# Performance work log

Measured on AMD Instinct MI355X. Metric: run time of the kernel, lower is better.

The kernel has to match this reference:

```python
import math
import jax
import jax.numpy as jnp
from jax import lax
import numpy as np

D_MODEL = 1024
BATCH = 2
SEQ = 8192
DEPTH = 2

N_META = 16
BLOCK = 128
META_PAD = BLOCK - N_META
ROPE_THETA = 10000.0
LN_EPS = 1e-5
NEG = -1e30

DA_HEADS = 4
DA_DIM = 64
WB_HEADS = 8
WB_KV = 2
WB_DIM = 64
WINDOW = 128
MC_HEADS = 4
MC_QK = 128
MC_V = 128
CONV_W = 3
N_BRANCH = 3
BRANCH_W = 512
N_GROUPS = 4
EXP_PER_GROUP = 8
N_EXPERTS = N_GROUPS * EXP_PER_GROUP
TOP_K = 2
D_EXPERT = 512

A_Q = DA_HEADS * 2 * DA_DIM
A_K = DA_HEADS * 2 * DA_DIM
A_V = DA_HEADS * 2 * DA_DIM
B_Q = WB_HEADS * WB_DIM
B_K = WB_KV * WB_DIM
B_V = WB_KV * WB_DIM
C_Q = MC_HEADS * MC_QK
C_K = MC_HEADS * MC_QK
C_V = MC_HEADS * MC_V
C_O = MC_HEADS * MC_V
C_G = 4 * MC_HEADS
GATE_W = N_BRANCH * D_MODEL
SPLITS = (A_Q, A_K, A_V, B_Q, B_K, B_V, C_Q, C_K, C_V, C_O, C_G, GATE_W)
D_IN = sum(SPLITS)


F32 = jnp.float32


def layer_norm(x, g, b):
    x32 = x.astype(F32)
    mu = x32.mean(-1, keepdims=True)
    var = jnp.square(x32 - mu).mean(-1, keepdims=True)
    return ((x32 - mu) * lax.rsqrt(var + LN_EPS) * g.astype(F32) + b.astype(F32)).astype(x.dtype)


def rope_tables(length, dim):
    pos = jnp.arange(length, dtype=F32)
    inv = 1.0 / (ROPE_THETA ** (jnp.arange(0, dim, 2, dtype=F32) / dim))
    ang = pos[:, None] * inv[None, :]
    return jnp.cos(ang), jnp.sin(ang)


def apply_rope(x, cos, sin):
    shape = (cos.shape[0],) + (1,) * (x.ndim - 3) + (cos.shape[1],)
    c = cos.reshape(shape).astype(x.dtype)
    s = sin.reshape(shape).astype(x.dtype)
    x1, x2 = jnp.split(x, 2, axis=-1)
    return jnp.concatenate([x1 * c - x2 * s, x2 * c + x1 * s], axis=-1)


def pad_front(x, n, value=0.0):
    return jnp.pad(x, [(0, 0), (n, 0)] + [(0, 0)] * (x.ndim - 2), constant_values=value)


def diff_attention(q, k, v, lam, lam_init, norm_g):
    bsz, length = q.shape[:2]
    qp = pad_front(q, META_PAD)
    nb = qp.shape[1] // BLOCK
    qb = qp.reshape(bsz, nb, BLOCK, DA_HEADS, 2, DA_DIM).transpose(1, 0, 2, 3, 4, 5)
    scale = DA_DIM ** -0.5

    def one_block(qblk):
        s = jnp.einsum('bqhcd,bkhcd->bhcqk', qblk, k).astype(F32) * scale
        p = jax.nn.softmax(s, axis=-1)
        a = p[:, :, 0] - lam * p[:, :, 1]
        return jnp.einsum('bhqk,bkhe->bqhe', a.astype(v.dtype), v)

    o = lax.map(one_block, qb)
    o = o.transpose(1, 0, 2, 3, 4).reshape(bsz, nb * BLOCK, DA_HEADS, 2 * DA_DIM)[:, META_PAD:]
    o32 = o.astype(F32)
    o32 = o32 * lax.rsqrt(jnp.mean(jnp.square(o32), -1, keepdims=True) + LN_EPS) * norm_g.astype(F32) * (1.0 - lam_init)
    return o32.astype(v.dtype).reshape(bsz, length, A_V)


def windowed_gqa(q, k, v, sink):
    bsz, length = q.shape[:2]
    lp = length + META_PAD
    nb = lp // BLOCK
    grp = WB_HEADS // WB_KV
    qb = pad_front(q, META_PAD).reshape(bsz, nb, BLOCK, WB_KV, grp, WB_DIM)
    k_meta, v_meta = k[:, :N_META], v[:, :N_META]

    def band(t):
        tp = jnp.pad(t, [(0, 0), (META_PAD + BLOCK, BLOCK), (0, 0), (0, 0)])
        tp = tp.reshape(bsz, nb + 2, BLOCK, WB_KV, WB_DIM)
        return jnp.concatenate([tp[:, :-2], tp[:, 1:-1], tp[:, 2:]], axis=2)

    kb, vb = band(k), band(v)
    scale = WB_DIM ** -0.5
    s_band = jnp.einsum('bnqkgd,bnskd->bnkgqs', qb, kb).astype(F32) * scale
    s_meta = jnp.einsum('bnqkgd,bmkd->bnkgqm', qb, k_meta).astype(F32) * scale
    qidx = jnp.arange(nb)[:, None] * BLOCK + jnp.arange(BLOCK)[None, :]
    kidx = (jnp.arange(nb)[:, None] - 1) * BLOCK + jnp.arange(3 * BLOCK)[None, :]
    valid = ((kidx[:, None, :] >= BLOCK) & (kidx[:, None, :] < lp)
             & (jnp.abs(qidx[:, :, None] - kidx[:, None, :]) <= WINDOW))
    s_band = jnp.where(valid[None, :, None, None], s_band, NEG)
    s_sink = jnp.broadcast_to(sink.astype(F32).reshape(1, 1, WB_KV, grp, 1, 1), s_meta.shape[:-1] + (1,))
    p = jax.nn.softmax(jnp.concatenate([s_band, s_meta, s_sink], axis=-1), axis=-1)
    p_band = p[..., :3 * BLOCK].astype(v.dtype)
    p_meta = p[..., 3 * BLOCK:3 * BLOCK + N_META].astype(v.dtype)
    o = (jnp.einsum('bnkgqs,bnskd->bnqkgd', p_band, vb)
         + jnp.einsum('bnkgqm,bmkd->bnqkgd', p_meta, v_meta))
    return o.reshape(bsz, lp, B_Q)[:, META_PAD:]


def mlstm_direction(q, k, v, li, lf):
    bsz, lp, heads, dk = q.shape
    dv = v.shape[-1]
    nch = lp // BLOCK

    def chunks(t):
        return jnp.moveaxis(t.reshape((bsz, nch, BLOCK, heads) + t.shape[3:]), 3, 1)

    qc, kc, vc, lic, lfc = chunks(q), chunks(k), chunks(v), chunks(li), chunks(lf)
    b = jnp.cumsum(lfc, axis=-1)
    g = b[..., -1]
    a = g[..., None] - b + lic
    tril = jnp.tril(jnp.ones((BLOCK, BLOCK), dtype=bool))
    dmat = jnp.where(tril, b[..., :, None] - b[..., None, :] + lic[..., None, :], NEG)

    def step(carry, inp):
        c_st, n_st, m_st = carry
        k_i, v_i, a_i, g_i = inp
        m_new = jnp.maximum(g_i + m_st, a_i.max(-1))
        decay = jnp.exp(g_i + m_st - m_new)
        w = jnp.exp(a_i - m_new[..., None])
        c_new = decay[..., None, None] * c_st + jnp.einsum('bhc,bhcd,bhce->bhde', w, k_i, v_i)
        n_new = decay[..., None] * n_st + jnp.einsum('bhc,bhcd->bhd', w, k_i)
        return (c_new, n_new, m_new), (c_st, n_st, m_st)

    init = (jnp.zeros((bsz, heads, dk, dv), F32), jnp.zeros((bsz, heads, dk), F32), jnp.zeros((bsz, heads), F32))
    xs = (jnp.moveaxis(kc, 2, 0), jnp.moveaxis(vc, 2, 0), jnp.moveaxis(a, 2, 0), jnp.moveaxis(g, 2, 0))
    _, (c_prev, n_prev, m_prev) = lax.scan(step, init, xs)
    c_prev = jnp.moveaxis(c_prev, 0, 2)
    n_prev = jnp.moveaxis(n_prev, 0, 2)
    m_prev = jnp.moveaxis(m_prev, 0, 2)
    inter_log = b + m_prev[..., None]
    m_t = jnp.maximum(inter_log, dmat.max(-1))
    inter = jnp.exp(inter_log - m_t)
    s = jnp.einsum('bhncd,bhnsd->bhncs', qc, kc) * jnp.exp(dmat - m_t[..., None])
    num = inter[..., None] * jnp.einsum('bhncd,bhnde->bhnce', qc, c_prev) + jnp.einsum('bhncs,bhnse->bhnce', s, vc)
    den = inter * jnp.einsum('bhncd,bhnd->bhnc', qc, n_prev) + s.sum(-1)
    h = num / jnp.maximum(jnp.abs(den), jnp.exp(-m_t))[..., None]
    return jnp.moveaxis(h, 1, 3).reshape(bsz, lp, heads, dv)


def mlstm_mixer(cq, ck, cv, co, cg, conv_w, conv_b, gate_b, norm_g):
    bsz, length, _ = cq.shape
    qk = jnp.concatenate([cq, ck], axis=-1)
    qk = lax.conv_general_dilated(qk, conv_w[:, None, :].astype(qk.dtype), (1,), [(CONV_W // 2, CONV_W // 2)],
                                  dimension_numbers=('NWC', 'WIO', 'NWC'), feature_group_count=C_Q + C_K)
    qk = jax.nn.silu(qk + conv_b.astype(qk.dtype)).astype(F32)
    q = qk[..., :C_Q].reshape(bsz, length, MC_HEADS, MC_QK)
    k = qk[..., C_Q:].reshape(bsz, length, MC_HEADS, MC_QK) * (MC_QK ** -0.5)
    v = cv.astype(F32).reshape(bsz, length, MC_HEADS, MC_V)
    gates = (cg.astype(F32) + gate_b.astype(F32)).reshape(bsz, length, 4, MC_HEADS)
    li_f = gates[:, :, 0]
    lf_f = jax.nn.log_sigmoid(gates[:, :, 1])
    li_b = gates[:, :, 2]
    lf_b = jax.nn.log_sigmoid(gates[:, :, 3])
    qp, kp, vp = pad_front(q, META_PAD), pad_front(k, META_PAD), pad_front(v, META_PAD)
    h_f = mlstm_direction(qp, kp, vp, pad_front(li_f, META_PAD, NEG), pad_front(lf_f, META_PAD))

    def flip(t):
        return jnp.flip(t, axis=1)

    h_b = flip(mlstm_direction(flip(qp), flip(kp), flip(vp),
                               flip(pad_front(li_b, META_PAD, NEG)), flip(pad_front(lf_b, META_PAD))))
    h = h_f[:, META_PAD:] + h_b[:, META_PAD:]
    mu = h.mean(-1, keepdims=True)
    var = jnp.square(h - mu).mean(-1, keepdims=True)
    hn = (h - mu) * lax.rsqrt(var + LN_EPS) * norm_g.astype(F32).reshape(MC_HEADS, MC_V)
    return (hn.reshape(bsz, length, C_V) * jax.nn.sigmoid(co.astype(F32))).astype(cq.dtype)


def token_mixer(h, cos, sin, lam_init, w_in, conv_w, conv_b, gate_b, lam_q1, lam_k1, lam_q2, lam_k2,
                diff_g, sink, mlstm_g, w_branch, w_out):
    bsz, length, _ = h.shape
    z = h @ w_in
    cuts = np.cumsum(SPLITS)[:-1].tolist()
    aq, ak, av, bq, bk, bv, cq, ck, cv, co, cg, gz = jnp.split(z, cuts, axis=-1)
    qa = apply_rope(aq.reshape(bsz, length, DA_HEADS, 2, DA_DIM), cos, sin)
    ka = apply_rope(ak.reshape(bsz, length, DA_HEADS, 2, DA_DIM), cos, sin)
    va = av.reshape(bsz, length, DA_HEADS, 2 * DA_DIM)
    lam = (jnp.exp(jnp.sum(lam_q1.astype(F32) * lam_k1.astype(F32)))
           - jnp.exp(jnp.sum(lam_q2.astype(F32) * lam_k2.astype(F32))) + lam_init)
    out_a = diff_attention(qa, ka, va, lam, lam_init, diff_g)
    qb = apply_rope(bq.reshape(bsz, length, WB_HEADS, WB_DIM), cos, sin)
    kb = apply_rope(bk.reshape(bsz, length, WB_KV, WB_DIM), cos, sin)
    vb = bv.reshape(bsz, length, WB_KV, WB_DIM)
    out_b = windowed_gqa(qb, kb, vb, sink)
    out_c = mlstm_mixer(cq, ck, cv, co, cg, conv_w, conv_b, gate_b, mlstm_g)
    gates = jax.nn.sigmoid(gz.reshape(bsz, length, N_BRANCH, D_MODEL))
    merged = (gates[:, :, 0] * (out_a @ w_branch[0])
              + gates[:, :, 1] * (out_b @ w_branch[1])
              + gates[:, :, 2] * (out_c @ w_branch[2]))
    return merged @ w_out


def hier_moe(h, w_rg, b_rg, w_re, b_re, w_gate, w_up, w_down):
    bsz, length, dm = h.shape
    n_tok = bsz * length
    xf = h.reshape(n_tok, dm)
    g_logits = (xf @ w_rg).astype(F32) + b_rg.astype(F32)
    g_prob = jax.nn.softmax(g_logits, axis=-1)
    g_sel = jnp.argmax(g_logits, axis=-1)
    p_grp = jnp.max(g_prob, axis=-1)
    e_logits = ((xf @ w_re).astype(F32) + b_re.astype(F32)).reshape(n_tok, N_GROUPS, EXP_PER_GROUP)
    e_logits = e_logits[jnp.arange(n_tok), g_sel]
    top_v, top_i = lax.top_k(e_logits, TOP_K)
    w_tok = jax.nn.softmax(top_v, axis=-1) * p_grp[:, None]
    expert = g_sel[:, None].astype(jnp.int32) * EXP_PER_GROUP + top_i.astype(jnp.int32)
    n_assign = n_tok * TOP_K
    n_blocks = -(-(n_assign + N_EXPERTS * (BLOCK - 1)) // BLOCK)
# ... rest of the reference not shown
```

## Files before the change

### kernel.hip

```cpp
#include <hip/hip_runtime.h>
#include <stdint.h>

#define DI __device__ __forceinline__
typedef unsigned short bf16_t;
typedef __attribute__((ext_vector_type(8))) short bf16x8;
typedef __attribute__((ext_vector_type(16))) float f32x16;
typedef __attribute__((ext_vector_type(2))) float f32x2;
typedef __attribute__((ext_vector_type(4))) float f32x4;
typedef __attribute__((ext_vector_type(4))) unsigned u32x4;
typedef __attribute__((ext_vector_type(2))) unsigned u32x2;
typedef __attribute__((ext_vector_type(2))) __bf16 bf16x2v;
#define MFMA32(a, b, c) __builtin_amdgcn_mfma_f32_32x32x16_bf16((a), (b), (c), 0, 0, 0)

constexpr int NB = 2, SEQ = 8192, NMETA = 16, L = 8208, T = NB * L, TP = 16512, D = 1024;
constexpr int DIN = 7440, DINP = 7680;
constexpr int LPAD = 8320, NCH = 65, MPAD = 112, LK = 8256;
constexpr int NEXP = 32, CAP = 2 * T, HROWS = 2 * T + NEXP * 256;
constexpr int NT = 256;
constexpr int CSTR = 64;
constexpr float LN_EPS = 1e-5f;
constexpr float NEGF = -1e30f;
constexpr int SMEM_TQ = 65536 + 4096 + 64;
constexpr float ALPHA = 1.41421356237309515f;
constexpr float QSCALE = 0.125f * 1.44269504088896341f;
// ... 902 lines not shown
      if (part && ((((t - t0) * 2 + kb) & 3) != w)) continue;
      bf16x8 pf[2][2];
      _Pragma("unroll") for (int c = 0; c < 2; ++c) {
        f32x16 s;
        _Pragma("unroll") for (int r = 0; r < 16; ++r) s[r] = -m[c];
        const int krow = kb * 32 + kswap(lr);
        const char* kp = st + c * 8192 + krow * 128;
        _Pragma("unroll") for (int ks = 0; ks < 4; ++ks) s = MFMA32(*(const bf16x8*)(kp + (((2 * ks + lh) ^ swz(krow)) << 4)), qf[c][ks], s);
        if (t == NTILE - 1) {
          _Pragma("unroll") for (int r = 0; r < 16; ++r) if (t * 64 + kb * 32 + keyoff(r, lh) >= L) s[r] = -3.0e38f;
        }
        float mx = s[0];
        _Pragma("unroll") for (int r = 1; r < 16; ++r) mx = fmaxf(mx, s[r]);
        if (__any(mx > DA_THR)) {
          asm volatile("; rare: move the softmax reference" ::: "memory");
          const float dlt = fmaxf(xmax32(mx), 0.f);
          const float al = fexp2(-dlt);
          m[c] += dlt; ls[c] *= al;
          _Pragma("unroll") for (int d = 0; d < 4; ++d) _Pragma("unroll") for (int r = 0; r < 16; ++r) O[c][d][r] *= al;
          _Pragma("unroll") for (int r = 0; r < 16; ++r) s[r] -= dlt;
        }
        float rsum = 0.f;
        _Pragma("unroll") for (int r = 0; r < 16; ++r) { const float pv = fexp2(s[r]); s[r] = pv; rsum += pv; }
        ls[c] += rsum;
        pf[c][0] = packfrag(s, 0); pf[c][1] = packfrag(s, 1);
      }
      _Pragma("unroll") for (int d = 0; d < 4; ++d) {
        const int vrow = 32 * d + lr;
        const char* vp = st + 16384 + vrow * 128;
        const bf16x8 v0 = *(const bf16x8*)(vp + (((kb * 4 + lh) ^ swz(vrow)) << 4));
        const bf16x8 v1 = *(const bf16x8*)(vp + (((kb * 4 + 2 + lh) ^ swz(vrow)) << 4));
        _Pragma("unroll") for (int c = 0; c < 2; ++c) { O[c][d] = MFMA32(v0, pf[c][0], O[c][d]); O[c][d] = MFMA32(v1, pf[c][1], O[c][d]); }
      }
    }
  }
  _Pragma("unroll") for (int c = 0; c < 2; ++c) ls[c] = xsum32(ls[c]);
  if (part) {
    dattn_merge4(O, m, ls, smem, lane, w);
    if (w == 0) {
      float* pb = (float*)P.merged + (size_t)it * DA_PART + lane;
      _Pragma("unroll") for (int c = 0; c < 2; ++c) {
        _Pragma("unroll") for (int d = 0; d < 4; ++d) {
          float* pp = pb + (c * 4 + d) * 1024;
          asm volatile("" : "+v"(pp));
          _Pragma("unroll") for (int r = 0; r < 16; ++r) pp[r * 64] = O[c][d][r];
        }
        pb[8192 + c * 64] = m[c]; pb[8192 + 128 + c * 64] = ls[c];
      }
    }
    return;
  }
  dattn_finish(P, l, bh, q0, O, ls, lr, lh);
}
DI void da_qk(f32x16& s, const char* st, int c, int kb, int lr, int lh, const bf16x8 (&qf)[4]) {
  s = zero16();
  const int krow = kb * 32 + kswap(lr);
  const char* kp = st + c * 8192 + krow * 128;
  _Pragma("unroll") for (int ks = 0; ks < 4; ++ks) s = MFMA32(*(const bf16x8*)(kp + (((2 * ks + lh) ^ swz(krow)) << 4)), qf[ks], s);
}
DI void dattn_item8(const Params& P, int l, int it, char* smem_wg) {
  int tid = rtid(); asm volatile("" : "+v"(tid));
  const int lane = tid & 63, w = __builtin_amdgcn_readfirstlane(tid >> 6), g = w & 3, c = w >> 2, lr = lane & 31, lh = lane >> 5;
  const int bh = it & 7, jq = it >> 3;
  const int q0 = jq * 128 + 32 * g;
  constexpr int NT8 = (L + 127) / 128;
  bf16x8 qf[4];
  _Pragma("unroll") for (int ks = 0; ks < 4; ++ks) qf[ks] = ldfrag(P.qa + ((size_t)(bh * 2 + c) * L + q0 + lr) * 64 + 16 * ks + 8 * lh);
  f32x16 O[4];
  float m, ls = 0.f;
  {
    f32x16 s = zero16();
    const bf16_t* kp = P.ka + ((size_t)(bh * 2 + c) * L + kswap(lr)) * 64 + 8 * lh;
    _Pragma("unroll") for (int ks = 0; ks < 4; ++ks) s = MFMA32(ldfrag(kp + 16 * ks), qf[ks], s);
    float mx = s[0];
    _Pragma("unroll") for (int r = 1; r < 16; ++r) mx = fmaxf(mx, s[r]);
    m = xmax32(mx);
    _Pragma("unroll") for (int d = 0; d < 4; ++d) O[d] = zero16();
  }
  const unsigned vk = (unsigned)((g * 8 + (lane >> 3)) * 128 + (((lane & 7) ^ (4 * (g & 1) + (lane >> 4))) << 4));
  const unsigned vv = (unsigned)((g * 8 + (lane >> 3)) * (LK * 2) + (((lane & 7) ^ (4 * (g & 1) + (lane >> 4))) << 4));
  constexpr int ST8 = 2 * DA_STAGE;
  __syncthreads();
  dattn_issue(P, bh, c * 64, smem_wg + c * DA_STAGE, vk, vv, g);
  for (int t = 0; t < NT8; ++t) {
    __syncthreads();
    if (t + 1 < NT8) dattn_issue(P, bh, (t + 1) * 128 + c * 64, smem_wg + ((t + 1) & 1) * ST8 + c * DA_STAGE, vk, vv, g);
    const char* stt = smem_wg + (t & 1) * ST8;
    f32x16 S[4];
    _Pragma("unroll") for (int b = 0; b < 4; ++b) da_qk(S[b], stt + (b >> 1) * DA_STAGE, c, b & 1, lr, lh, qf);
    if (t == NT8 - 1) {
      asm volatile("; last key tile: mask" ::: "memory");
      _Pragma("unroll") for (int b = 0; b < 4; ++b) _Pragma("unroll") for (int r = 0; r < 16; ++r) if (t * 128 + b * 32 + keyoff(r, lh) >= L) S[b][r] = -3.0e38f;
    }
    float mx = S[0][0];
    _Pragma("unroll") for (int b = 0; b < 4; ++b) _Pragma("unroll") for (int r = 0; r < 16; ++r) mx = fmaxf(mx, S[b][r]);
    if (__any(mx - m > DA_THR)) {
      asm volatile("; rare: move the softmax reference" ::: "memory");
      const float dlt = fmaxf(xmax32(mx) - m, 0.f);
      const float al = fexp2(-dlt);
      m += dlt; ls *= al;
      _Pragma("unroll") for (int d = 0; d < 4; ++d) _Pragma("unroll") for (int r = 0; r < 16; ++r) O[d][r] *= al;
    }
    f32x2 rs2 = mk2(0.f, 0.f);
    const f32x2 mm = mk2(m, m);
    _Pragma("unroll") for (int h2 = 0; h2 < 2; ++h2) {
      bf16x8 pf[2][2];
      _Pragma("unroll") for (int kb = 0; kb < 2; ++kb) {
        f32x16& s = S[2 * h2 + kb];
        _Pragma("unroll") for (int i = 0; i < 8; ++i) {
          f32x2 x = mk2(s[2 * i], s[2 * i + 1]) - mm;
          x.x = fexp2(x.x); x.y = fexp2(x.y);
          s[2 * i] = x.x; s[2 * i + 1] = x.y;
          rs2 += x;
        }
        pf[kb][0] = packfrag(s, 0); pf[kb][1] = packfrag(s, 1);
      }
      const char* st = stt + h2 * DA_STAGE;
      _Pragma("unroll") for (int kb = 0; kb < 2; ++kb) _Pragma("unroll") for (int d = 0; d < 4; ++d) {
        const int vrow = 32 * d + lr;
        const char* vp = st + 16384 + vrow * 128;
        const bf16x8 v0 = *(const bf16x8*)(vp + (((kb * 4 + lh) ^ swz(vrow)) << 4));
        const bf16x8 v1 = *(const bf16x8*)(vp + (((kb * 4 + 2 + lh) ^ swz(vrow)) << 4));
        O[d] = MFMA32(v0, pf[kb][0], O[d]); O[d] = MFMA32(v1, pf[kb][1], O[d]);
      }
    }
    ls += rs2.x + rs2.y;
  }
  ls = xsum32(ls);
  float* xf = (float*)smem_wg + g * 4096;
  __syncthreads();
  if (c == 1) {
    const float i1 = P.lam[l] / ls;
    _Pragma("unroll") for (int d = 0; d < 4; ++d) _Pragma("unroll") for (int r = 0; r < 16; ++r) xf[(d * 16 + r) * 64 + lane] = O[d][r] * i1;
  }
  __syncthreads();
  if (c == 0) {
    const int b = bh >> 2, hh = bh & 3;
    const float omli = P.lam[2 + l], i0 = 1.f / ls;
    float ss = 0.f;
    _Pragma("unroll") for (int d = 0; d < 4; ++d) _Pragma("unroll") for (int r = 0; r < 16; ++r) { const float o = O[d][r] * i0 - xf[(d * 16 + r) * 64 + lane]; O[d][r] = o; ss += o * o; }
    ss = xsum32(ss);
    const float rs = rsqrtf(ss * (1.f / 128.f) + LN_EPS);
    const size_t tok = (size_t)b * L + q0 + lr;
    _Pragma("unroll") for (int d = 0; d < 4; ++d) _Pragma("unroll") for (int rg = 0; rg < 4; ++rg) {
      const int dv = 32 * d + 8 * rg + 4 * lh;
      const f32x4 g4 = *(const f32x4*)(P.diff_g + l * 128 + dv);
      u32x2 ou;
      ou.x = pk2(O[d][4 * rg + 0] * rs * g4.x * omli, O[d][4 * rg + 1] * rs * g4.y * omli);
      ou.y = pk2(O[d][4 * rg + 2] * rs * g4.z * omli, O[d][4 * rg + 3] * rs * g4.w * omli);
      *(u32x2*)(P.oa + tok * 512 + hh * 128 + dv) = ou;
    }
  }
}
DI void dattn_combine(const Params& P, int l, int bh, char* smem) {
  const int tid = otid(), lane = tid & 63, w = tid >> 6, lr = lane & 31, lh = lane >> 5;
  f32x16 O[2][4];
  float m[2], ls[2];
  __syncthreads();
  for (int k = 0; k < 16; ++k) {
    const float* pb = (const float*)P.merged + (size_t)(bh + 8 * (w * 16 + k)) * DA_PART + lane;
    _Pragma("unroll") for (int c = 0; c < 2; ++c) {
      const float mb = pb[8192 + c * 64], lb = pb[8192 + 128 + c * 64];
      float fa, fb;
      if (k == 0) { m[c] = mb; ls[c] = lb; fa = 0.f; fb = 1.f; }
      else { const float M = fmaxf(m[c], mb); fa = fexp2(m[c] - M); fb = fexp2(mb - M); ls[c] = ls[c] * fa + lb * fb; m[c] = M; }
      _Pragma("unroll") for (int d = 0; d < 4; ++d) {
        const float* pp = pb + (c * 4 + d) * 1024;
        asm volatile("" : "+v"(pp));
        _Pragma("unroll") for (int r = 0; r < 16; ++r) {
          const float ov = pp[r * 64];
          O[c][d][r] = k == 0 ? ov : O[c][d][r] * fa + ov * fb;
        }
      }
    }
  }
  dattn_merge4(O, m, ls, smem, lane, w);
  if (w == 0) dattn_finish(P, l, bh, 8192, O, ls, lr, lh);
}

DI void swa_item(const Params& P, int l, int it, char* smem) {
  const int tid = otid(), lane = tid & 63, w = tid >> 6, lr = lane & 31, lh = lane >> 5;
  const int NQT = (L + 31) / 32;
  const int bk = it / NQT, qt = it % NQT, b = bk >> 1, kv = bk & 1, hq = kv * 4 + w;
  const int q0 = qt * 32;
  const int qi = min(q0 + lr, L - 1);
  bf16x8 qf[4];
  _Pragma("unroll") for (int ks = 0; ks < 4; ++ks) qf[ks] = ldfrag(P.qb + ((size_t)(b * 8 + hq) * L + qi) * 64 + 16 * ks + 8 * lh);
  f32x16 O[2]; O[0] = zero16(); O[1] = zero16();
  float m = P.sink[l * 8 + hq] * 1.44269504088896341f, ls = 1.f;
  const bf16_t* kbase = P.kb + (size_t)(b * 2 + kv) * L * 64;
  const bf16_t* vbase = P.vbT + (size_t)(b * 2 + kv) * 64 * LK;
  const int qpos = q0 + lr;
  char* wk = smem + w * 16384;
  char* wv = wk + 8192;
  bf16x8 tk[2][2][4], tv[2][2][4];
#define SWA_LDK(dst, bi_) { const int k1_ = (bi_) == 0 ? 0 : q0 - 160 + 32 * (bi_); \
    _Pragma("unroll") for (int i = 0; i < 4; ++i) { const int krow_ = min(max(k1_ + 8 * i + (lane >> 3), 0), L - 1); dst[i] = ldfrag(kbase + (size_t)krow_ * 64 + (lane & 7) * 8); } }
#define SWA_LDV(dst, bi_) { const int k0_ = (bi_) == 0 ? 0 : q0 - 160 + 32 * (bi_); const int kc0_ = min(max(k0_, 0), LK - 32); \
    _Pragma("unroll") for (int i = 0; i < 4; ++i) dst[i] = ldfrag(vbase + (size_t)(16 * i + (lane >> 2)) * LK + kc0_ + (lane & 3) * 8); }
  SWA_LDK(tk[0][0], 0) SWA_LDK(tk[0][1], 1) SWA_LDV(tv[0][0], 0) SWA_LDV(tv[0][1], 1)
  __builtin_amdgcn_sched_barrier(0);
  _Pragma("unroll") for (int pr = 0; pr < 5; ++pr) {
    const int cp = pr & 1;
    _Pragma("unroll") for (int x = 0; x < 2; ++x) _Pragma("unroll") for (int i = 0; i < 4; ++i) {
      const int r = 8 * i + (lane >> 3);
      *(bf16x8*)(wk + x * 4096 + r * 128 + ((((lane & 7)) ^ swz(r)) << 4)) = tk[cp][x][i];
      const int rv = 16 * i + (lane >> 2);
      *(bf16x8*)(wv + x * 4096 + rv * 64 + ((((lane & 3)) ^ ((rv >> 2) & 3)) << 4)) = tv[cp][x][i];
    }
    __builtin_amdgcn_sched_barrier(0);
    if (pr + 1 < 5) { SWA_LDK(tk[cp ^ 1][0], 2 * pr + 2) SWA_LDK(tk[cp ^ 1][1], 2 * pr + 3) SWA_LDV(tv[cp ^ 1][0], 2 * pr + 2) SWA_LDV(tv[cp ^ 1][1], 2 * pr + 3) }
    __builtin_amdgcn_sched_barrier(0);
    f32x16 s[2];
    _Pragma("unroll") for (int x = 0; x < 2; ++x) {
      s[x] = zero16();
      const int krow = kswap(lr);
      _Pragma("unroll") for (int ks = 0; ks < 4; ++ks) s[x] = MFMA32(*(const bf16x8*)(wk + x * 4096 + krow * 128 + (((2 * ks + lh) ^ swz(krow)) << 4)), qf[ks], s[x]);
    }
    float mx = -3.0e38f;
    _Pragma("unroll") for (int x = 0; x < 2; ++x) {
      const int bi = 2 * pr + x;
      const int k0 = bi == 0 ? 0 : q0 - 160 + 32 * bi;
      _Pragma("unroll") for (int r = 0; r < 16; ++r) {
        const int kj = k0 + keyoff(r, lh);
        bool ok;
        if (bi == 0) ok = kj < NMETA;
        else ok = kj >= NMETA && kj < L && kj >= qpos - 128 && kj <= qpos + 128;
        const float v = ok ? s[x][r] : -3.0e38f;
        s[x][r] = v; mx = fmaxf(mx, v);
      }
    }
    mx = xmax32(mx);
    const float mn = fmaxf(m, mx);
    const float al = fexp2(m - mn);
    float rsum = 0.f;
    _Pragma("unroll") for (int x = 0; x < 2; ++x) _Pragma("unroll") for (int r = 0; r < 16; ++r) { const float pv = fexp2(s[x][r] - mn); s[x][r] = pv; rsum += pv; }
    rsum = xsum32(rsum);
    ls = ls * al + rsum; m = mn;
    _Pragma("unroll") for (int d = 0; d < 2; ++d) _Pragma("unroll") for (int r = 0; r < 16; ++r) O[d][r] *= al;
    _Pragma("unroll") for (int x = 0; x < 2; ++x) {
      const bf16x8 p0 = packfrag(s[x], 0), p1 = packfrag(s[x], 1);
      _Pragma("unroll") for (int d = 0; d < 2; ++d) {
        const int vrow = 32 * d + lr;
        const char* vp = wv + x * 4096 + vrow * 64;
        const int sx = (vrow >> 2) & 3;
        O[d] = MFMA32(*(const bf16x8*)(vp + ((lh ^ sx) << 4)), p0, O[d]);
        O[d] = MFMA32(*(const bf16x8*)(vp + (((2 + lh) ^ sx) << 4)), p1, O[d]);
      }
    }
    __builtin_amdgcn_sched_barrier(0);
  }
#undef SWA_LDK
#undef SWA_LDV
  if (qpos < L) {
    const float inv = 1.f / ls;
    const size_t tok = (size_t)b * L + qpos;
    _Pragma("unroll") for (int d = 0; d < 2; ++d) _Pragma("unroll") for (int rg = 0; rg < 4; ++rg) {
      const int dv = 32 * d + 8 * rg + 4 * lh;
      u32x2 ou;
      ou.x = pk2(O[d][4 * rg + 0] * inv, O[d][4 * rg + 1] * inv);
      ou.y = pk2(O[d][4 * rg + 2] * inv, O[d][4 * rg + 3] * inv);
      *(u32x2*)(P.ob + tok * 512 + hq * 64 + dv) = ou;
    }
  }
}

constexpr int P3_MT = TP / 128, P3_NT = D / 128;
DI void tail_reduce(const f32x16& acc, char* smem_wg, int w, int lane, float (&v)[2]) {
  float* red = (float*)smem_wg;
  __syncthreads();
  _Pragma("unroll") for (int r = 0; r < 16; ++r) red[(w * 16 + r) * 64 + lane] = acc[r];
  __syncthreads();
  _Pragma("unroll") for (int j = 0; j < 2; ++j) {
    float s = 0.f;
    _Pragma("unroll") for (int x = 0; x < 8; ++x) s += red[(x * 16 + 2 * w + j) * 64 + lane];
    v[j] = s;
  }
  __syncthreads();
}
DI void p3a_tail(const Params& P, char* smem_wg, int wg) {
  int tid = rtid(); asm volatile("" : "+v"(tid));
  const int lane = tid & 63, w = tid >> 6, lr = lane & 31, lh = lane >> 5;
  const int n0 = 32 * wg, k0 = 64 * w + 8 * lh;
  f32x16 tot = zero16();
  _Pragma("unroll 1") for (int br = 0; br < 3; ++br) {
    const bf16_t* A = P.oa + ((size_t)br * TP + 16384 + lr) * 512 + k0;
    const bf16_t* B = P.w_br_t + ((size_t)br * 1024 + n0 + lr) * 512 + k0;
    f32x16 part = zero16();
    _Pragma("unroll") for (int ks = 0; ks < 4; ++ks) part = MFMA32(ldfrag(A + 16 * ks), ldfrag(B + 16 * ks), part);
    _Pragma("unroll") for (int r = 0; r < 16; ++r) tot[r] += bf2f(P.gz[(size_t)(16384 + crow(r, lh)) * 3072 + br * 1024 + n0 + lr]) * part[r];
  }
  float v[2];
  tail_reduce(tot, smem_wg, w, lane, v);
  _Pragma("unroll") for (int j = 0; j < 2; ++j) P.merged[(size_t)(16384 + crow(2 * w + j, lh)) * D + n0 + lr] = f2bf(v[j]);
}
DI void p3b_tail(const Params& P, char* smem_wg, int wg) {
  int tid = rtid(); asm volatile("" : "+v"(tid));
  const int lane = tid & 63, w = tid >> 6, lr = lane & 31, lh = lane >> 5;
  const int n0 = 32 * wg, k0 = 128 * w + 8 * lh;
  const bf16_t* A = P.merged + (size_t)(16384 + lr) * D + k0;
  const bf16_t* B = P.w_out_t + (size_t)(n0 + lr) * D + k0;
  f32x16 acc = zero16();
  _Pragma("unroll") for (int ks = 0; ks < 8; ++ks) acc = MFMA32(ldfrag(A + 16 * ks), ldfrag(B + 16 * ks), acc);
  float v[2];
  tail_reduce(acc, smem_wg, w, lane, v);
  _Pragma("unroll") for (int j = 0; j < 2; ++j) { float* hp = P.h + (size_t)(16384 + crow(2 * w + j, lh)) * D + n0 + lr; *hp = ALPHA * (*hp) + v[j]; }
// ... 424 lines not shown
  DI bool next(int i, g8::Unit& u) const {
    const int Lq = i * G + c; int pm, pn;
    if (Lq < 65 * 25) { g8::grid_lin(Lq, 65, 25, pm, pn); u.tag = 0; u.a = hb + (size_t)pm * 256 * D * 2; u.b = w + (size_t)pn * 256 * D * 2; }
    else if (Lq < 65 * 25 + 5 * 65) { g8::grid_lin(Lq - 65 * 25, 5, 65, pm, pn); u.tag = 1; u.a = w + (size_t)(6400 + pm * 256) * D * 2; u.b = hb + (size_t)pn * 256 * D * 2; }
    else return false;
    u.pm = pm; u.pn = pn; return true;
  }
  DI void arows(const g8::Unit&, int, unsigned (&)[2]) const {}
};
DI u32x4 pack8(const g8::f32x4& a, const g8::f32x4& b) { u32x4 o; o.x = pk2(a[0], a[1]); o.y = pk2(a[2], a[3]); o.z = pk2(b[0], b[1]); o.w = pk2(b[2], b[3]); return o; }
struct EpiP1 {
  static constexpr bool PERM = true;
  char* ws;
  DI bool keep(const g8::Unit&) const { return false; }
  DI void operator()(g8::f32x4 (&acc)[2][2][4][2], const g8::Unit& u, int wr, int wc, int fr, int fq) const {
    char* wb = ws; asm volatile("" : "+s"(wb));
    if (u.tag == 0) {
      const int r0 = u.pm * 256 + 64 * wr + fr;
      _Pragma("unroll") for (int bj = 0; bj < 2; ++bj) {
        const int c0 = u.pn * 256 + 128 * bj + 32 * wc;
        const int c = c0 + 8 * fq;
        if (c0 < 1664) {
          const int u64 = c0 >> 6, q = ((c0 >> 5) & 1) * 4 + fq;
          bf16_t* base; int nh, uu; float sc;
          if (u64 < 8) { base = (bf16_t*)(wb + WL.qa); nh = 8; uu = u64; sc = QSCALE; }
          else if (u64 < 16) { base = (bf16_t*)(wb + WL.ka); nh = 8; uu = u64 - 8; sc = 1.f; }
          else if (u64 < 24) { base = (bf16_t*)(wb + WL.qb); nh = 8; uu = u64 - 16; sc = QSCALE; }
          else { base = (bf16_t*)(wb + WL.kb); nh = 2; uu = u64 - 24; sc = 1.f; }
          const f32x2* cs = (const f32x2*)(wb + WL.cs);
          _Pragma("unroll") for (int ai = 0; ai < 2; ++ai) {
            g8::f32x4 c01[4], c23[4];
            _Pragma("unroll") for (int m = 0; m < 4; ++m) {
              const int t = r0 + 128 * ai + 16 * m, tt = min(t, T - 1), b = tt >= L ? 1 : 0, pos = tt - b * L;
              const g8::f32x4* cp = (const g8::f32x4*)(cs + (size_t)pos * 32 + 4 * q);
              c01[m] = cp[0]; c23[m] = cp[1];
            }
            __builtin_amdgcn_sched_barrier(0);
            _Pragma("unroll") for (int m = 0; m < 4; ++m) {
              const int t = r0 + 128 * ai + 16 * m, tt = min(t, T - 1), b = tt >= L ? 1 : 0, pos = tt - b * L;
              const g8::f32x4 x1 = acc[ai][bj][m][0], x2 = acc[ai][bj][m][1];
              g8::f32x4 o1, o2;
              o1[0] = (x1[0] * c01[m][0] - x2[0] * c01[m][1]) * sc; o2[0] = (x2[0] * c01[m][0] + x1[0] * c01[m][1]) * sc;
              o1[1] = (x1[1] * c01[m][2] - x2[1] * c01[m][3]) * sc; o2[1] = (x2[1] * c01[m][2] + x1[1] * c01[m][3]) * sc;
              o1[2] = (x1[2] * c23[m][0] - x2[2] * c23[m][1]) * sc; o2[2] = (x2[2] * c23[m][0] + x1[2] * c23[m][1]) * sc;
              o1[3] = (x1[3] * c23[m][2] - x2[3] * c23[m][3]) * sc; o2[3] = (x2[3] * c23[m][2] + x1[3] * c23[m][3]) * sc;
              if (t < T) *(u32x4*)(base + ((size_t)(b * nh + uu) * L + pos) * 64 + 8 * q) = pack8(o1, o2);
            }
            __builtin_amdgcn_sched_barrier(0);
          }
        } else if (c0 < 6272) {
          bf16_t* dst0; int stride; bool sig = false;
          if (c0 < 2176) { dst0 = (bf16_t*)(wb + WL.cq) + (c - 1664); stride = 512; }
          else if (c0 < 2688) { dst0 = (bf16_t*)(wb + WL.ck) + (c - 2176); stride = 512; }
          else if (c0 < 3200) { dst0 = (bf16_t*)(wb + WL.co) + (c - 2688); stride = 512; }
          else { dst0 = (bf16_t*)(wb + WL.gz) + (c - 3200); stride = 3072; sig = true; }
          _Pragma("unroll") for (int ai = 0; ai < 2; ++ai) _Pragma("unroll") for (int m = 0; m < 4; ++m) {
            const int t = r0 + 128 * ai + 16 * m;
            g8::f32x4 v0 = acc[ai][bj][m][0], v1 = acc[ai][bj][m][1];
            if (sig) { _Pragma("unroll") for (int e = 0; e < 4; ++e) { v0[e] = fmaxf(sigmoidf_(v0[e]), 1e-12f); v1[e] = fmaxf(sigmoidf_(v1[e]), 1e-12f); } }
            if (t < T) *(u32x4*)(dst0 + (size_t)t * stride) = pack8(v0, v1);
          }
        } else if (c0 == 6272) {
          if (fq < 2) {
            float* cg = (float*)(wb + WL.cg);
            _Pragma("unroll") for (int ai = 0; ai < 2; ++ai) _Pragma("unroll") for (int m = 0; m < 4; ++m) {
              const int t = r0 + 128 * ai + 16 * m;
              if (t < T) { g8::f32x4* d = (g8::f32x4*)(cg + (size_t)t * 16 + 8 * fq); d[0] = acc[ai][bj][m][0]; d[1] = acc[ai][bj][m][1]; }
            }
          }
        }
      }
    } else {
      const int chb0 = u.pm * 256 + 64 * wr;
      _Pragma("unroll") for (int ai = 0; ai < 2; ++ai) _Pragma("unroll") for (int m = 0; m < 4; ++m) {
        const int chb = chb0 + 128 * ai + 16 * m;
        if (chb < 1152) {
          const int ch = chb + fr; bf16_t* rp; size_t bs;
          if (chb < 512) { rp = (bf16_t*)(wb + WL.vaT) + (size_t)ch * LK; bs = (size_t)512 * LK; }
          else if (chb < 640) { rp = (bf16_t*)(wb + WL.vbT) + (size_t)(ch - 512) * LK; bs = (size_t)128 * LK; }
          else { rp = (bf16_t*)(wb + WL.cvT) + (size_t)(ch - 640) * LPAD + MPAD; bs = (size_t)512 * LPAD; }
          _Pragma("unroll") for (int bj = 0; bj < 2; ++bj) {
            const int t0 = u.pn * 256 + 128 * bj + 32 * wc + 8 * fq;
            if (t0 < T) { const int b = t0 >= L ? 1 : 0, pos0 = t0 - b * L; *(u32x4*)(rp + b * bs + pos0) = pack8(acc[ai][bj][m][0], acc[ai][bj][m][1]); }
          }
        }
      }
    }
  }
};
DI void phase_p1(const Params& P, int l, char* smem_wg, int bid, int nblk) {
  SchedP1 S; S.hb = (const char*)P.hb; S.w = (const char*)P.w_in_t; S.G = nblk >> 1; S.c = bid >> 1;
  EpiP1 E; E.ws = (char*)P.h - WL.h;
  g8::gemm_phase((g8::lds_u8*)smem_wg, D, S, E);
}

struct KArgs { const float* in[28]; float* out; char* ws; };
typedef const __attribute__((address_space(4))) KArgs* KAP;
DI Params make_params(KAP k) {
  Params P;
  P.x = k->in[0]; P.meta = k->in[1]; P.ln_in_g = k->in[2]; P.ln_in_b = k->in[3]; P.w_in = k->in[4]; P.conv_w = k->in[5]; P.conv_b = k->in[6]; P.gate_b = k->in[7];
  P.lam_q1 = k->in[8]; P.lam_k1 = k->in[9]; P.lam_q2 = k->in[10]; P.lam_k2 = k->in[11]; P.diff_g = k->in[12]; P.sink = k->in[13]; P.mlstm_g = k->in[14];
  P.w_branch = k->in[15]; P.w_out = k->in[16]; P.ln1_g = k->in[17]; P.ln1_b = k->in[18]; P.ln2_g = k->in[19]; P.ln2_b = k->in[20]; P.w_rg = k->in[21]; P.b_rg = k->in[22];
  P.w_re = k->in[23]; P.b_re = k->in[24]; P.w_gate = k->in[25]; P.w_up = k->in[26]; P.w_down = k->in[27];
  P.out = k->out;
  char* ws = k->ws;
  P.h = (float*)(ws + WL.h); P.hb = (bf16_t*)(ws + WL.hb); P.w_in_t = (bf16_t*)(ws + WL.w_in_t); P.w_br_t = (bf16_t*)(ws + WL.w_br_t); P.w_out_t = (bf16_t*)(ws + WL.w_out_t);
  P.cs = (f32x2*)(ws + WL.cs); P.lam = (float*)(ws + WL.lam); P.ctl = (unsigned*)(ws + WL.ctl); P.rwp = (float*)(ws + WL.rwp); P.rgb = (float*)(ws + WL.rgb); P.counts = (int*)(ws + WL.counts); P.tok_slot = (int*)(ws + WL.tok_slot); P.tok_w = (float*)(ws + WL.tok_w);
  P.slot_tok = (int*)(ws + WL.slot_tok); P.mstat = (float*)(ws + WL.mstat); P.nvec = (float*)(ws + WL.nvec); P.wgt = (float*)(ws + WL.wgt); P.bcum = (float*)(ws + WL.bcum);
  P.ligate = (float*)(ws + WL.ligate);
  P.qa = (bf16_t*)(ws + WL.qa); P.ka = (bf16_t*)(ws + WL.ka); P.vaT = (bf16_t*)(ws + WL.vaT); P.qb = (bf16_t*)(ws + WL.qb); P.kb = (bf16_t*)(ws + WL.kb); P.vbT = (bf16_t*)(ws + WL.vbT);
  P.cq = (bf16_t*)(ws + WL.cq); P.ck = (bf16_t*)(ws + WL.ck); P.merged = P.cq; P.cvT = (bf16_t*)(ws + WL.cvT); P.co = (bf16_t*)(ws + WL.co); P.cg = (float*)(ws + WL.cg);
  P.gz = (bf16_t*)(ws + WL.gz); P.qc = (bf16_t*)(ws + WL.qc); P.kc = (bf16_t*)(ws + WL.kc); P.kcT = (bf16_t*)(ws + WL.kcT); P.U = (float*)(ws + WL.U);
  P.w_gu_t = (bf16_t*)(ws + WL.w_gu_t); P.w_dn_t = (bf16_t*)(ws + WL.w_dn_t); P.H = (bf16_t*)(ws + WL.H); P.ys = (bf16_t*)(ws + WL.ys);
  P.oa = (bf16_t*)k->out; P.ob = P.oa + (size_t)TP * 512; P.oc = P.ob + (size_t)TP * 512;
  return P;
}

constexpr int SMEM_BYTES = 2 * DA_STAGE + 4096 + 256;
constexpr int WG_LDS = 2 * SMEM_BYTES + 64 + 256;
static_assert(WIDTAB_OFF == 2 * SMEM_BYTES + 64, "wave-slot table offset");
#define PH(...) { KAP k_ = ka; int bid = bid0, nblk = nblk0; asm volatile("" : "+s"(k_), "+s"(bid), "+s"(nblk)); const Params P = make_params(k_); __VA_ARGS__; }
__global__ void __launch_bounds__(512, 2) mega(KArgs kargs) {
  extern __shared__ __attribute__((aligned(16))) char smem_wg[];
  (void)kargs;
  const KAP ka = (KAP)__builtin_amdgcn_kernarg_segment_ptr();
  {
    const unsigned hw = (unsigned)__builtin_amdgcn_s_getreg((5 << 11) | 4) & 63u;
    *(volatile LAS int*)(size_t)(WIDTAB_OFF + 4 * hw) = (int)(threadIdx.x >> 6);
  }
  __syncthreads();
  const int half = __builtin_amdgcn_readfirstlane(rtid() >> 8);
  char* smem = smem_wg + half * SMEM_BYTES;
  const int bid0 = 2 * blockIdx.x + half, nblk0 = 2 * gridDim.x;
  volatile LAS unsigned* st = (volatile LAS unsigned*)(smem_wg + 2 * SMEM_BYTES);
  volatile LAS int* wgq = (volatile LAS int*)(smem_wg + 2 * SMEM_BYTES + 16);
  if (rtid() == 0) { st[0] = 0u; st[1] = 0u; }
  __syncthreads();
  const XcdBarrier xb = xcd_barrier_post((unsigned*)(ka->ws + WL.bar), st);

  PH(phase_prologue(P, bid, nblk))
  PH(phase_router_prep(P, bid, nblk))
  PH(phase_wconv_small(P, 0, smem, bid, nblk))
  xcd_barrier(xb);
  auto layer = [&](const int l) __attribute__((always_inline)) {
    PH(phase_zero_pads(P, bid, nblk))
    PH(phase_p1(P, l, smem_wg, bid, nblk))
    xcd_barrier(xb);
    PH(phase_mprep(P, l, smem, bid, nblk))
    xcd_barrier(xb);
    for (int it = bid0; it < 512; it += nblk0) PH(dattn_item(P, l, it, true, smem))
    PH(phase_mscan(P, bid, nblk))
    xcd_barrier(xb);
    {
      for (int it = (int)blockIdx.x; it < 512; it += (int)gridDim.x) PH(dattn_item8(P, l, it, smem_wg))
      unsigned* qctr = (unsigned*)(ka->ws + WL.ctl) + (l * 8 + 5) * 16;
      const int NP = 4 + 4 * NCH + 2 * 257;
      for (;;) {
        __syncthreads();
        if (rtid() == 0) wgq[0] = (int)xb_add(qctr, 1u);
        __syncthreads();
        const int pr = wgq[0];
        if (pr >= NP) break;
        if (pr < 4) PH(dattn_combine(P, l, 2 * pr + half, smem))
        else if (pr < 4 + 4 * NCH) PH(mout_item(P, l, 2 * (pr - 4) + half, smem))
        else PH(swa_item(P, l, 2 * (pr - 4 - 4 * NCH) + half, smem))
      }
    }
    xcd_barrier(xb);
    PH(phase_p3a(P, l, smem, smem_wg, bid, nblk))
    xcd_barrier(xb);
    PH(phase_p3b(P, l, smem, smem_wg, bid, nblk))
    xcd_barrier(xb);
    PH(phase_p4(P, l, smem, bid, nblk))
    PH(phase_wconv_experts(P, l, smem, half, wgq))
    xcd_barrier(xb);
    PH(phase_p5a(P, l, smem_wg, bid, nblk))
    xcd_barrier(xb);
    PH(phase_p5b(P, l, smem_wg, bid, nblk))
    xcd_barrier(xb);
    PH(phase_p6(P, l, smem, bid, nblk))
    if (l == 0) PH(phase_wconv_small(P, 1, smem, bid, nblk))
    xcd_barrier(xb);
  };
  layer(0);
  layer(1);
}

extern "C" void kernel_launch(void* const* d_in, const int* in_sizes, int n_in, void* d_out, int out_size, void* d_ws, size_t ws_size, hipStream_t stream) {
  (void)in_sizes; (void)n_in; (void)out_size;
  if (WL.need > ws_size) return;
  KArgs a{};
  for (int i = 0; i < 28; ++i) a.in[i] = (const float*)d_in[i];
  a.out = (float*)d_out; a.ws = (char*)d_ws;
  static int grid = 0;
  if (!grid) {
    int dev = 0, cus = 0, per_cu = 0;
    (void)hipGetDevice(&dev);
    (void)hipDeviceGetAttribute(&cus, hipDeviceAttributeMultiprocessorCount, dev);
    (void)hipFuncSetAttribute((const void*)mega, hipFuncAttributeMaxDynamicSharedMemorySize, WG_LDS);
    (void)hipOccupancyMaxActiveBlocksPerMultiprocessor(&per_cu, (const void*)mega, 512, WG_LDS);
    if (per_cu > 1) per_cu = 1;
    if (per_cu < 1) per_cu = 1;
    grid = cus * per_cu;
  }
  (void)hipMemsetAsync((char*)d_ws + WL.bar, 0, WL.h - WL.bar, stream);
  hipLaunchKernelGGL(mega, dim3(grid), dim3(512), WG_LDS, stream, a);
}
```

Before: 2.758 ms.

## Process 256 queries per workgroup in differential attention with shared K/V staging

Adds a dattn_item16 variant in which all waves of a workgroup own distinct 32-query slices (256 queries per item) and share double-buffered K/V tiles staged into LDS through global_load_lds. Each item sweeps the whole key range with a lazy-rescale online softmax. Work items drop from 512 to 256, which halves the K/V reads from global memory per query. The trade-off is fewer parallel items for the persistent grid, which could leave CUs idle and unbalanced. Also, the later dattn_combine loop still reads merged partials that this path may no longer produce, since dattn_finish is called directly.

```diff
diff --git a/kernel.hip b/kernel.hip
--- a/kernel.hip
+++ b/kernel.hip
@@ -1078,6 +1078,77 @@
     }
   }
 }
+DI void dattn_item16(const Params& P, int l, int it, char* smem_wg) {
+  int tid = rtid(); asm volatile("" : "+v"(tid));
+  const int lane = tid & 63, w = __builtin_amdgcn_readfirstlane(tid >> 6), w4 = w & 3, ih = w >> 2, lr = lane & 31, lh = lane >> 5;
+  const int bh = it & 7, jq = it >> 3;
+  const int q0 = jq * 256 + 32 * w;
+  constexpr int NTILE = (L + 63) / 64;
+  bf16x8 qf[2][4];
+  _Pragma("unroll") for (int c = 0; c < 2; ++c) _Pragma("unroll") for (int ks = 0; ks < 4; ++ks)
+    qf[c][ks] = ldfrag(P.qa + ((size_t)(bh * 2 + c) * L + q0 + lr) * 64 + 16 * ks + 8 * lh);
+  f32x16 O[2][4];
+  float m[2], ls[2];
+  _Pragma("unroll") for (int c = 0; c < 2; ++c) {
+    f32x16 s = zero16();
+    const bf16_t* kp = P.ka + ((size_t)(bh * 2 + c) * L + kswap(lr)) * 64 + 8 * lh;
+    _Pragma("unroll") for (int ks = 0; ks < 4; ++ks) s = MFMA32(ldfrag(kp + 16 * ks), qf[c][ks], s);
+    float mx = s[0];
+    _Pragma("unroll") for (int r = 1; r < 16; ++r) mx = fmaxf(mx, s[r]);
+    m[c] = xmax32(mx); ls[c] = 0.f;
+    _Pragma("unroll") for (int d = 0; d < 4; ++d) O[c][d] = zero16();
+  }
+  const unsigned sw16 = (unsigned)(((lane & 7) ^ (4 * (w4 & 1) + (lane >> 4))) << 4);
+  const char* gsrc = ih == 0 ? (const char*)(P.ka + (size_t)(bh * 2) * L * 64) + (size_t)(w4 * 8 + (lane >> 3)) * 128 + sw16
+                             : (const char*)(P.vaT + (size_t)bh * 128 * LK) + (size_t)(w4 * 8 + (lane >> 3)) * (LK * 2) + sw16;
+#define DA16_ISSUE(t_, st_) _Pragma("unroll") for (int i_ = 0; i_ < 4; ++i_) { \
+    const char* src_ = ih == 0 ? gsrc + (size_t)(t_) * (64 * 128) + (size_t)(i_ >> 1) * (L * 128) + (i_ & 1) * 4096 : gsrc + (size_t)(t_) * 128 + (size_t)i_ * 32 * LK * 2; \
+    __builtin_amdgcn_global_load_lds((const unsigned*)src_, (lds_u32*)(smem_wg + (st_) * DA_STAGE + ((ih * 4 + i_) * 4 + w4) * 1024), 16, 0, 0); }
+  __syncthreads();
+  DA16_ISSUE(0, 0)
+  for (int t = 0; t < NTILE; ++t) {
+    __syncthreads();
+    if (t + 1 < NTILE) { DA16_ISSUE(t + 1, (t + 1) & 1) }
+    const char* st = smem_wg + (t & 1) * DA_STAGE;
+    _Pragma("unroll") for (int kb = 0; kb < 2; ++kb) {
+      bf16x8 pf[2][2];
+      _Pragma("unroll") for (int c = 0; c < 2; ++c) {
+        f32x16 s;
+        _Pragma("unroll") for (int r = 0; r < 16; ++r) s[r] = -m[c];
+        const int krow = kb * 32 + kswap(lr);
+        const char* kp = st + c * 8192 + krow * 128;
+        _Pragma("unroll") for (int ks = 0; ks < 4; ++ks) s = MFMA32(*(const bf16x8*)(kp + (((2 * ks + lh) ^ swz(krow)) << 4)), qf[c][ks], s);
+        if (t == NTILE - 1) {
+          _Pragma("unroll") for (int r = 0; r < 16; ++r) if (t * 64 + kb * 32 + keyoff(r, lh) >= L) s[r] = -3.0e38f;
+        }
+        float mx = s[0];
+        _Pragma("unroll") for (int r = 1; r < 16; ++r) mx = fmaxf(mx, s[r]);
+        if (__any(mx > DA_THR)) {
+          asm volatile("; rare: move the softmax reference" ::: "memory");
+          const float dlt = fmaxf(xmax32(mx), 0.f);
+          const float al = fexp2(-dlt);
+          m[c] += dlt; ls[c] *= al;
+          _Pragma("unroll") for (int d = 0; d < 4; ++d) _Pragma("unroll") for (int r = 0; r < 16; ++r) O[c][d][r] *= al;
+          _Pragma("unroll") for (int r = 0; r < 16; ++r) s[r] -= dlt;
+        }
+        float rsum = 0.f;
+        _Pragma("unroll") for (int r = 0; r < 16; ++r) { const float pv = fexp2(s[r]); s[r] = pv; rsum += pv; }
+        ls[c] += rsum;
+        pf[c][0] = packfrag(s, 0); pf[c][1] = packfrag(s, 1);
+      }
+      _Pragma("unroll") for (int d = 0; d < 4; ++d) {
+        const int vrow = 32 * d + lr;
+        const char* vp = st + 16384 + vrow * 128;
+        const bf16x8 v0 = *(const bf16x8*)(vp + (((kb * 4 + lh) ^ swz(vrow)) << 4));
+        const bf16x8 v1 = *(const bf16x8*)(vp + (((kb * 4 + 2 + lh) ^ swz(vrow)) << 4));
+        _Pragma("unroll") for (int c = 0; c < 2; ++c) { O[c][d] = MFMA32(v0, pf[c][0], O[c][d]); O[c][d] = MFMA32(v1, pf[c][1], O[c][d]); }
+      }
+    }
+  }
+#undef DA16_ISSUE
+  _Pragma("unroll") for (int c = 0; c < 2; ++c) ls[c] = xsum32(ls[c]);
+  dattn_finish(P, l, bh, q0, O, ls, lr, lh);
+}
 DI void dattn_combine(const Params& P, int l, int bh, char* smem) {
   const int tid = otid(), lane = tid & 63, w = tid >> 6, lr = lane & 31, lh = lane >> 5;
   f32x16 O[2][4];
@@ -1808,7 +1879,7 @@
     PH(phase_mscan(P, bid, nblk))
     xcd_barrier(xb);
     {
-      for (int it = (int)blockIdx.x; it < 512; it += (int)gridDim.x) PH(dattn_item8(P, l, it, smem_wg))
+      for (int it = (int)blockIdx.x; it < 256; it += (int)gridDim.x) PH(dattn_item16(P, l, it, smem_wg))
       unsigned* qctr = (unsigned*)(ka->ws + WL.ctl) + (l * 8 + 5) * 16;
       const int NP = 4 + 4 * NCH + 2 * 257;
       for (;;) {
```

New measurement: 2.695 ms. 1.02x faster.
